# Optimization experiments

Hardware: AMD Instinct MI355X
Metric: run time of the kernel (lower is better)

The kernel has to match this reference:

```python
import math
import jax
import jax.numpy as jnp
from jax import lax

D_MODEL = 1024
BATCH = 2
SEQ = 8192
DEPTH = 2

GRID_W = 64
CTX_LEN = 256
EPS = 1e-6
F32 = jnp.float32

F_GROUPS = 4
F_GROUP_DIM = D_MODEL // 16
F_WIDTH = F_GROUPS * F_GROUP_DIM
DA_HEADS = 4
DA_QK_DIM = D_MODEL // 16
DA_V_DIM = 2 * DA_QK_DIM
DA_QK_WIDTH = DA_HEADS * 2 * DA_QK_DIM
DA_WIDTH = DA_HEADS * DA_V_DIM
ATT_SCALE = DA_QK_DIM ** -0.5
QBLOCK = 128
ROPE_BASE = 10000.0
CV_WIDTH = D_MODEL // 4
CONV_TAPS = 31
POOL_WINDOWS = (2, 4, 8, 16)
P_GROUP_DIM = D_MODEL // 16
P_WIDTH = len(POOL_WINDOWS) * P_GROUP_DIM
N_BRANCH = 4
D_FF = ((8 * D_MODEL // 3 + 127) // 128) * 128
FFN_TAPS = 3

OFF_F = 0
OFF_Q = OFF_F + F_WIDTH
OFF_K = OFF_Q + DA_QK_WIDTH
OFF_V = OFF_K + DA_QK_WIDTH
OFF_C = OFF_V + DA_WIDTH
OFF_P = OFF_C + 2 * CV_WIDTH
OFF_G = OFF_P + P_WIDTH
IN_WIDTH = OFF_G + N_BRANCH * D_MODEL


def rmsnorm(x, g):
    xf = x.astype(F32)
    y = xf * lax.rsqrt(jnp.mean(xf * xf, axis=-1, keepdims=True) + EPS)
    return (y * g.astype(F32)).astype(x.dtype)


def layernorm(x, g, b):
    xf = x.astype(F32)
    mu = jnp.mean(xf, axis=-1, keepdims=True)
    var = jnp.mean(jnp.square(xf - mu), axis=-1, keepdims=True)
    return ((xf - mu) * lax.rsqrt(var + EPS) * g.astype(F32) + b.astype(F32)).astype(x.dtype)


def dwconv(x, w, b):
    taps = w.shape[0]
    pad = (taps - 1) // 2
    y = lax.conv_general_dilated(x, w[:, None, :].astype(x.dtype), (1,), [(pad, taps - 1 - pad)],
                                 dimension_numbers=('NWC', 'WIO', 'NWC'),
                                 feature_group_count=x.shape[-1])
    return y + b


def axial_tables(rows, dtype):
    nf = DA_QK_DIM // 4
    inv = ROPE_BASE ** (-jnp.arange(nf, dtype=F32) / nf)
    r = jnp.repeat(jnp.arange(rows, dtype=F32), GRID_W)
    col = jnp.tile(jnp.arange(GRID_W, dtype=F32), rows)
    ar = r[:, None] * inv
    ac = col[:, None] * inv
    sh = (rows * GRID_W, 1, 1, nf)
    return (jnp.cos(ar).reshape(sh).astype(dtype), jnp.sin(ar).reshape(sh).astype(dtype),
            jnp.cos(ac).reshape(sh).astype(dtype), jnp.sin(ac).reshape(sh).astype(dtype))


def rot_half(x, cos, sin):
    m = x.shape[-1] // 2
    x1, x2 = x[..., :m], x[..., m:]
    return jnp.concatenate([x1 * cos - x2 * sin, x2 * cos + x1 * sin], axis=-1)


def axial_rope(x, rope):
    cos_r, sin_r, cos_c, sin_c = rope
    n = x.shape[-1] // 2
    return jnp.concatenate([rot_half(x[..., :n], cos_r, sin_r), rot_half(x[..., n:], cos_c, sin_c)], axis=-1)


def diff_attention(q, k, v, lam):
    b, lq = q.shape[0], q.shape[1]
    nb = lq // QBLOCK
    qb = (q * ATT_SCALE).reshape(b, nb, QBLOCK, DA_HEADS, 2, DA_QK_DIM).swapaxes(0, 1)

    def block(qi):
        s = jnp.einsum('bqhmd,bkhmd->bhmqk', qi, k).astype(F32)
        pr = jax.nn.softmax(s, axis=-1)
        w = pr[:, :, 0] - lam * pr[:, :, 1]
        return jnp.einsum('bhqk,bkhd->bqhd', w.astype(v.dtype), v)

    o = lax.map(block, qb)
    return o.swapaxes(0, 1).reshape(b, lq, DA_HEADS, DA_V_DIM)


def fourier_mix(u):
    b, l, _ = u.shape
    ug = u.astype(F32).reshape(b, l, F_GROUPS, F_GROUP_DIM)
    y = jnp.real(jnp.fft.fft2(ug, axes=(1, 3), norm='ortho'))
    return y.reshape(b, l, F_WIDTH).astype(u.dtype)


def conformer_conv(u, dw_w, dw_b, ln_g, ln_b):
    a, gt = jnp.split(u, 2, axis=-1)
    z = a * jax.nn.sigmoid(gt)
    z = dwconv(z, dw_w, dw_b)
    z = layernorm(z, ln_g, ln_b)
    return jax.nn.silu(z)


def multiscale_pool(u, pool_w, pool_scale):
    b, l, _ = u.shape
    uf = u.astype(F32)
    csum = jnp.concatenate([jnp.zeros((b, 1, P_WIDTH), F32), jnp.cumsum(uf, axis=1)], axis=1)
    t = jnp.arange(l)
    means = []
    for g, win in enumerate(POOL_WINDOWS):
        lo = jnp.clip(t - win // 2, 0, l - 1)
        hi = jnp.clip(t + win - win // 2 - 1, 0, l - 1)
        cs = csum[..., g * P_GROUP_DIM:(g + 1) * P_GROUP_DIM]
        cnt = (hi - lo + 1).astype(F32)[None, :, None]
        means.append((cs[:, hi + 1] - cs[:, lo]) / cnt)
    d = (jnp.concatenate(means, axis=-1) - uf).astype(u.dtype)
    d = d.reshape(b, l, len(POOL_WINDOWS), P_GROUP_DIM)
    y = jnp.einsum('blgc,gcd->blgd', d, pool_w).reshape(b, l, P_WIDTH)
    return y * pool_scale


def token_mixer(p, k_ctx, v_ctx, rope, lam, lam_init, subln_g, conv_dw_w, conv_dw_b, conv_ln_g, conv_ln_b,
                pool_w, pool_scale, wo_f, wo_a, wo_c, wo_p, w_out):
    b, l, _ = p.shape
    u_f = p[..., OFF_F:OFF_Q]
    q = p[..., OFF_Q:OFF_K].reshape(b, l, DA_HEADS, 2, DA_QK_DIM)
    k = p[..., OFF_K:OFF_V].reshape(b, l, DA_HEADS, 2, DA_QK_DIM)
    v = p[..., OFF_V:OFF_C].reshape(b, l, DA_HEADS, DA_V_DIM)
    u_c = p[..., OFF_C:OFF_P]
    u_p = p[..., OFF_P:OFF_G]
    gates = jax.nn.sigmoid(p[..., OFF_G:].astype(F32)).astype(p.dtype).reshape(b, l, N_BRANCH, D_MODEL)
    if rope is None:
        keys, vals = k, v
    else:
        q = axial_rope(q, rope)
        keys = jnp.concatenate([k_ctx, axial_rope(k, rope)], axis=1)
        vals = jnp.concatenate([v_ctx, v], axis=1)
    o_a = diff_attention(q, keys, vals, lam)
    o_a = (rmsnorm(o_a, subln_g) * (1.0 - lam_init)).reshape(b, l, DA_WIDTH)
    y = (gates[:, :, 0] * (fourier_mix(u_f) @ wo_f)
         + gates[:, :, 1] * (o_a @ wo_a)
         + gates[:, :, 2] * (conformer_conv(u_c, conv_dw_w, conv_dw_b, conv_ln_g, conv_ln_b) @ wo_c)
         + gates[:, :, 3] * (multiscale_pool(u_p, pool_w, pool_scale) @ wo_p))
    return y @ w_out


def conv_ffn(h, w_up, dw_w, dw_b, w_down):
    val, gt = jnp.split(h @ w_up, 2, axis=-1)
    gt = jax.nn.gelu(dwconv(gt, dw_w, dw_b), approximate=False)
    return (val * gt) @ w_down


def setup_inputs(seed: int = 0) -> dict:
    key = jax.random.key(seed)
    ks = jax.random.split(key, 30)

    def nrm(i, shape, s):
        return jax.random.normal(ks[i], shape, F32) * s

    L, D = DEPTH, D_MODEL
    return {
        "x": nrm(0, (BATCH, SEQ, D), 1.0),
        "c": nrm(1, (BATCH, D), 1.0),
        "ctx": nrm(2, (BATCH, CTX_LEN, D), 1.0),
        "c_ctx": nrm(3, (D,), 1.0),
        "norm1_g": 1.0 + nrm(4, (L, D), 0.02),
        "norm2_g": 1.0 + nrm(5, (L, D), 0.02),
        "ada_w": nrm(6, (L, D, 6 * D), 0.5 * D ** -0.5),
        "ada_b": nrm(7, (L, 6 * D), 0.02),
        "w_in": nrm(8, (L, D, IN_WIDTH), D ** -0.5),
        "lam_q1": nrm(9, (L, DA_QK_DIM), 0.1),
        "lam_k1": nrm(10, (L, DA_QK_DIM), 0.1),
        "lam_q2": nrm(11, (L, DA_QK_DIM), 0.1),
        "lam_k2": nrm(12, (L, DA_QK_DIM), 0.1),
        "subln_g": 1.0 + nrm(13, (L, DA_V_DIM), 0.02),
        "conv_dw_w": nrm(14, (L, CONV_TAPS, CV_WIDTH), CONV_TAPS ** -0.5),
        "conv_dw_b": nrm(15, (L, CV_WIDTH), 0.02),
        "conv_ln_g": 1.0 + nrm(16, (L, CV_WIDTH), 0.02),
        "conv_ln_b": nrm(17, (L, CV_WIDTH), 0.02),
        "pool_w": nrm(18, (L, len(POOL_WINDOWS), P_GROUP_DIM, P_GROUP_DIM), P_GROUP_DIM ** -0.5),
        "pool_scale": 1.0 + nrm(19, (L, P_WIDTH), 0.02),
        "wo_f": nrm(20, (L, F_WIDTH, D), F_WIDTH ** -0.5),
        "wo_a": nrm(21, (L, DA_WIDTH, D), DA_WIDTH ** -0.5),
        "wo_c": nrm(22, (L, CV_WIDTH, D), CV_WIDTH ** -0.5),
        "wo_p": nrm(23, (L, P_WIDTH, D), P_WIDTH ** -0.5),
        "w_out": nrm(24, (L, D, D), D ** -0.5),
        "w_up": nrm(25, (L, D, 2 * D_FF), D ** -0.5),
        "ffn_dw_w": nrm(26, (L, FFN_TAPS, D_FF), FFN_TAPS ** -0.5),
        "ffn_dw_b": nrm(27, (L, D_FF), 0.02),
        "w_down": nrm(28, (L, D_FF, D), D_FF ** -0.5),
        "final_g": 1.0 + nrm(29, (D,), 0.02),
    }


def reference(x, c, ctx, c_ctx, norm1_g, norm2_g, ada_w, ada_b, w_in, lam_q1, lam_k1, lam_q2, lam_k2,
              subln_g, conv_dw_w, conv_dw_b, conv_ln_g, conv_ln_b, pool_w, pool_scale, wo_f, wo_a, wo_c,
              wo_p, w_out, w_up, ffn_dw_w, ffn_dw_b, w_down, final_g):
    b = x.shape[0]
    n_ctx = ctx.shape[1]
    rows = x.shape[1] // GRID_W
    rope = axial_tables(rows, x.dtype)
    for l in range(DEPTH):
        last = l == DEPTH - 1
        lam_init = 0.8 - 0.6 * math.exp(-0.3 * l)
        lam = (jnp.exp(jnp.sum(lam_q1[l].astype(F32) * lam_k1[l].astype(F32)))
               - jnp.exp(jnp.sum(lam_q2[l].astype(F32) * lam_k2[l].astype(F32))) + lam_init)
        mod_x = (jax.nn.silu(c) @ ada_w[l] + ada_b[l])[:, None, :]
        mod_c = (jax.nn.silu(c_ctx) @ ada_w[l] + ada_b[l])[None, None, :]
        sh1, sc1, g1, sh2, sc2, g2 = jnp.split(mod_x, 6, axis=-1)
        csh1, csc1, cg1, csh2, csc2, cg2 = jnp.split(mod_c, 6, axis=-1)

        hc = rmsnorm(ctx, norm1_g[l]) * (1.0 + csc1) + csh1
        if last:
            kv_c = hc @ w_in[l][:, OFF_K:OFF_C]
        else:
            pc = hc @ w_in[l]
            kv_c = pc[..., OFF_K:OFF_C]
        k_c = kv_c[..., :DA_QK_WIDTH].reshape(b, n_ctx, DA_HEADS, 2, DA_QK_DIM)
        v_c = kv_c[..., DA_QK_WIDTH:].reshape(b, n_ctx, DA_HEADS, DA_V_DIM)

        hx = rmsnorm(x, norm1_g[l]) * (1.0 + sc1) + sh1
        x = x + g1 * token_mixer(hx @ w_in[l], k_c, v_c, rope, lam, lam_init, subln_g[l], conv_dw_w[l],
                                 conv_dw_b[l], conv_ln_g[l], conv_ln_b[l], pool_w[l], pool_scale[l],
                                 wo_f[l], wo_a[l], wo_c[l], wo_p[l], w_out[l])
        hx2 = rmsnorm(x, norm2_g[l]) * (1.0 + sc2) + sh2
        x = x + g2 * conv_ffn(hx2, w_up[l], ffn_dw_w[l], ffn_dw_b[l], w_down[l])

        if not last:
            ctx = ctx + cg1 * token_mixer(pc, None, None, None, lam, lam_init, subln_g[l], conv_dw_w[l],
                                          conv_dw_b[l], conv_ln_g[l], conv_ln_b[l], pool_w[l], pool_scale[l],
                                          wo_f[l], wo_a[l], wo_c[l], wo_p[l], w_out[l])
            hc2 = rmsnorm(ctx, norm2_g[l]) * (1.0 + csc2) + csh2
            ctx = ctx + cg2 * conv_ffn(hc2, w_up[l], ffn_dw_w[l], ffn_dw_b[l], w_down[l])
    return rmsnorm(x, final_g)
```

## Files before the change

### kernel.hip

```cpp
#include <hip/hip_runtime.h>
#include <cstdio>
#include <cstdint>

#define LAS __attribute__((address_space(3)))
#define GAS __attribute__((address_space(1)))
typedef unsigned short bf16_t;
typedef short bf16x8 __attribute__((ext_vector_type(8)));
typedef short s16x4 __attribute__((ext_vector_type(4)));
typedef float f32x2 __attribute__((ext_vector_type(2)));
typedef float f32x4 __attribute__((ext_vector_type(4)));
typedef float f32x16 __attribute__((ext_vector_type(16)));
typedef unsigned u32x2 __attribute__((ext_vector_type(2)));
typedef unsigned u32x4 __attribute__((ext_vector_type(4)));

#ifndef ATT_V
#define ATT_V 2
#endif
#ifndef MK_N_LAUNCHES
#define MK_N_LAUNCHES 1
#endif

constexpr int DM = 1024, SEQ = 8192, NBATCH = 2, CTXL = 256;
constexpr int ML = NBATCH * SEQ;
constexpr int MC = NBATCH * CTXL;
// ... 211 lines not shown
                for (int m = mh; m < mh + 2; ++m) { const int rr = ai * 128 + m * 16 + rl, t = t0 + rr; const bf16_t* gp = GT + (size_t)(R0 + rr) * 2816 + col;
                    gm[m] = (u32x4){0u, 0u, 0u, 0u}; gq[m] = (u32x4){0u, 0u, 0u, 0u}; g0[m] = *(const u32x4*)gp;
                    if (t > 0) gm[m] = *(const u32x4*)(gp - 2816);
                    if (t < L - 1) gq[m] = *(const u32x4*)(gp + 2816); }
                asm volatile("" ::: "memory");
#pragma unroll
                for (int m = mh; m < mh + 2; ++m) { const int rr = ai * 128 + m * 16 + rl;
                    f32x4 o[2];
#pragma unroll
                    for (int n = 0; n < 2; ++n) { f32x4 c;
#pragma unroll
                        for (int j = 0; j < 4; ++j) { const int e = 4 * n + j; const unsigned wm = gm[m][e >> 1], wz = g0[m][e >> 1], wp = gq[m][e >> 1];
                            const float xm = (e & 1) ? __uint_as_float(wm & 0xffff0000u) : __uint_as_float(wm << 16), xz = (e & 1) ? __uint_as_float(wz & 0xffff0000u) : __uint_as_float(wz << 16),
                                        xp = (e & 1) ? __uint_as_float(wp & 0xffff0000u) : __uint_as_float(wp << 16);
                            c[j] = w0[n][j] * xm + w1[n][j] * xz + w2[n][j] * xp + bb[n][j]; }
                        const f32x2 ga = gelu_pk((f32x2){c[0], c[1]}), gb = gelu_pk((f32x2){c[2], c[3]});
                        const f32x4 v = acc[ai][bj][m][n]; o[n] = (f32x4){v[0] * ga.x, v[1] * ga.y, v[2] * gb.x, v[3] * gb.y}; }
                    *(u32x4*)(H + (size_t)(R0 + rr) * 2816 + col) = pack8(o[0], o[1]); }
                asm volatile("" ::: "memory");
              }
            }
        }
    }
};

struct EpiBranch {
    static constexpr bool PERM = true, AFTER_DRAIN = false, RESCALE = true;
    const unsigned char* G; bf16_t* Y;
    __device__ __forceinline__ void rescale(f32x4 (&acc)[2][2][4][2], const Unit& u, int t, int wr, int wc, int fr, int fq) const {
        const int bp = (t == 4) ? 0 : (t == 12) ? 1 : 2;
        const __amdgpu_buffer_rsrc_t rs = __builtin_amdgcn_make_buffer_rsrc((void*)G, 0, MT * 4096, 0x00020000);
        const int voff = (u.pm * 256 + wr * 64 + fr) * 4096 + u.pn * 256 + wc * 32 + 8 * fq;
#pragma unroll
        for (int ai = 0; ai < 2; ++ai)
#pragma unroll
            for (int m = 0; m < 4; ++m) {
#pragma unroll
                for (int bj = 0; bj < 2; ++bj) { const int so = (ai * 128 + m * 16) * 4096 + bj * 128 + bp * 1024;
                    const u32x2 p = __builtin_bit_cast(u32x2, __builtin_amdgcn_raw_buffer_load_b64(rs, voff, so, 0)), q = __builtin_bit_cast(u32x2, __builtin_amdgcn_raw_buffer_load_b64(rs, voff, so + 1024, 0));
#pragma unroll
                    for (int n = 0; n < 2; ++n) { const unsigned pw = n ? p.y : p.x, qw = n ? q.y : q.x;
#pragma unroll
                        for (int j = 0; j < 4; ++j) acc[ai][bj][m][n][j] *= (float)((pw >> (8 * j)) & 255u) * __builtin_amdgcn_rcpf((float)((qw >> (8 * j)) & 255u)); } }
                asm volatile("" ::: "memory"); }
    }
    __device__ __forceinline__ void operator()(const f32x4 (&acc)[2][2][4][2], const Unit& u, int wr, int wc, int fr, int fq) const {
        const int row0 = u.pm * 256 + wr * 64 + fr, col0 = u.pn * 256 + wc * 32 + 8 * fq;
#pragma unroll
        for (int ai = 0; ai < 2; ++ai)
#pragma unroll
            for (int m = 0; m < 4; ++m)
#pragma unroll
                for (int bj = 0; bj < 2; ++bj) { const size_t r = (size_t)(row0 + ai * 128 + m * 16); const u32x2 p = *(const u32x2*)(G + r * 4096 + 3072 + col0 + bj * 128);
                    f32x4 o[2];
#pragma unroll
                    for (int n = 0; n < 2; ++n) { const unsigned pw = n ? p.y : p.x;
#pragma unroll
                        for (int j = 0; j < 4; ++j) o[n][j] = acc[ai][bj][m][n][j] * ((float)((pw >> (8 * j)) & 255u) * (1.0f / 255.0f)); }
                    *(u32x4*)(Y + r * 1024 + col0 + bj * 128) = pack8(o[0], o[1]); }
    }
};


struct SplitKOrder {
    int nsl, ksl, G, c;
    __device__ __forceinline__ bool next(int i, Unit& u) const { const int L = i * G + c; if (L >= 8 * nsl) return false; u.pm = (L >> 2) & 1; u.pn = L & 3; u.sl = L >> 3; u.ko = u.sl * ksl; return true; }
    __device__ __forceinline__ void a_ready(const Unit&) const {}
    __device__ __forceinline__ void done(const Unit&) const {}
};
struct EpiSlab {
    static constexpr bool PERM = false, AFTER_DRAIN = false, RESCALE = false;
    float* slab;
    __device__ __forceinline__ void operator()(const f32x4 (&acc)[2][2][4][2], const Unit& u, int wr, int wc, int fr, int fq) const {
        float* o = slab + (size_t)u.sl * 512 * 1024 + (size_t)(u.pm * 256 + wr * 64 + fr) * 1024 + u.pn * 256 + wc * 32 + 4 * fq;
#pragma unroll
        for (int ai = 0; ai < 2; ++ai)
#pragma unroll
            for (int m = 0; m < 4; ++m)
#pragma unroll
                for (int bj = 0; bj < 2; ++bj)
#pragma unroll
                    for (int n = 0; n < 2; ++n) *(f32x4*)(o + (size_t)(ai * 128 + m * 16) * 1024 + bj * 128 + n * 16) = acc[ai][bj][m][n];
    }
};
template <class Epi, class Sched, bool ALIGN_EPI = false, bool SP2 = false>
__device__ __forceinline__ void gemm_phase(PG8_LAS unsigned char* lds, const Gemm g, const Sched& S, const Epi& E, const int tid) {
    const int wid = __builtin_amdgcn_readfirstlane(tid >> 6), lane = tid & 63, wr = wid >> 2, wc = wid & 3, fr = lane & 15, fq = lane >> 4;
    const int K = g.ld ? g.ld : g.K  , nt = g.K / BK;
    unsigned voffA[2], voffB[2];
#pragma unroll
    for (int i = 0; i < 2; ++i) { int R, C; stage_rc(tid * 16 + i * 8192, R, C); const int Rb = Epi::PERM ? ((R & ~31) + perm32(R & 31)) : R;
        voffA[i] = (unsigned)(R * K + C) * 2u; voffB[i] = (unsigned)(Rb * K + C) * 2u; }
    const size_t kstep = (size_t)(BK * 2);
    const size_t hstep = (size_t)HALF * K * 2;
    const size_t tstep = 2 * hstep;
    const unsigned ldsw = (unsigned)wid * 1024u;
    const int aoff = lds_byte(wr * 64 + fr, fq * 8), boff = lds_byte(wc * 32 + fr, fq * 8);
#define PG8_SA(b, h) (((b) * 2 + (h)) * HTB)
#define PG8_SB(b, h) ((4 + (b) * 2 + (h)) * HTB)
#define PG8_STAGE(bufoff, gbase, voff) do { _Pragma("unroll") for (int _i = 0; _i < 2; ++_i) \
        __builtin_amdgcn_global_load_lds((const unsigned*)((const char*)(gbase) + (voff)[_i]), (PG8_LAS unsigned*)(lds + (bufoff) + ldsw + _i * 8192), 16, 0, 0); } while (0)
#define PG8_LDA(dst, b, h) do { _Pragma("unroll") for (int m = 0; m < 4; ++m) _Pragma("unroll") for (int k = 0; k < 2; ++k) dst[m][k] = *(const PG8_LAS bf16x8*)(lds + PG8_SA(b, h) + aoff + m * 2048 + k * 1024); } while (0)
#define PG8_LDB(dst, b, h) do { _Pragma("unroll") for (int n = 0; n < 2; ++n) _Pragma("unroll") for (int k = 0; k < 2; ++k) dst[n][k] = *(const PG8_LAS bf16x8*)(lds + PG8_SB(b, h) + boff + n * 2048 + k * 1024); } while (0)
#define PG8_MMA(ai, bj, At, Bt) do { __builtin_amdgcn_s_setprio(1); _Pragma("unroll") for (int m = 0; m < 4; ++m) _Pragma("unroll") for (int n = 0; n < 2; ++n) _Pragma("unroll") for (int k = 0; k < 2; ++k) \
        acc[ai][bj][m][n] = __builtin_amdgcn_mfma_f32_16x16x32_bf16(Bt[n][k], At[m][k], acc[ai][bj][m][n], 0, 0, 0); __builtin_amdgcn_s_setprio(0); } while (0)
#define PG8_WAIT_V(n) asm volatile("s_waitcnt vmcnt(" #n ")" ::: "memory")
#define PG8_WAIT_L(n) asm volatile("s_waitcnt lgkmcnt(" #n ")" ::: "memory")
#define PG8_BAR __builtin_amdgcn_s_barrier()
#define PG8_SCHED __builtin_amdgcn_sched_barrier(0)
    Unit cur, nxt; int ui = 0;
    if (!S.next(0, cur)) return;
    f32x4 acc[2][2][4][2];
#pragma unroll
    for (int a = 0; a < 2; ++a)
#pragma unroll
        for (int b = 0; b < 2; ++b)
#pragma unroll
            for (int m = 0; m < 4; ++m)
#pragma unroll
                for (int n = 0; n < 2; ++n) acc[a][b][m][n] = (f32x4){0.f, 0.f, 0.f, 0.f};
    bf16x8 At[4][2], B0[2][2], B1[2][2];
    const char* cA = (const char*)g.A + (size_t)cur.pm * tstep + (size_t)cur.ko * 2; const char* cB = (const char*)g.Bt + (size_t)cur.pn * tstep + (size_t)cur.ko * 2;
    S.a_ready(cur);
    if constexpr (SP2) {
        PG8_STAGE(PG8_SB(0, 0), cB, voffB); PG8_STAGE(PG8_SB(0, 1), cB + hstep, voffB); PG8_STAGE(PG8_SA(0, 0), cA, voffA); PG8_STAGE(PG8_SA(0, 1), cA + hstep, voffA);
        if (wr == 1) PG8_BAR;
        PG8_WAIT_V(2); PG8_BAR;
        PG8_STAGE(PG8_SB(1, 0), cB + kstep, voffB); PG8_STAGE(PG8_SA(1, 0), cA + kstep, voffA); PG8_STAGE(PG8_SB(1, 1), cB + hstep + kstep, voffB);
        PG8_WAIT_V(6); PG8_BAR;
    } else {
        PG8_STAGE(PG8_SB(0, 0), cB, voffB); PG8_STAGE(PG8_SA(0, 0), cA, voffA); PG8_STAGE(PG8_SB(0, 1), cB + hstep, voffB); PG8_STAGE(PG8_SA(0, 1), cA + hstep, voffA);
        if (wr == 1) PG8_BAR;
        PG8_WAIT_V(4); PG8_BAR;
        PG8_STAGE(PG8_SB(1, 0), cB + kstep, voffB); PG8_STAGE(PG8_SA(1, 0), cA + kstep, voffA); PG8_STAGE(PG8_SB(1, 1), cB + hstep + kstep, voffB);
        PG8_WAIT_V(6); PG8_BAR;
    }
    for (;;) {
        const bool has_next = S.next(ui + 1, nxt);
        const char* nA = has_next ? (const char*)g.A + (size_t)nxt.pm * tstep + (size_t)nxt.ko * 2 : cA; const char* nB = has_next ? (const char*)g.Bt + (size_t)nxt.pn * tstep + (size_t)nxt.ko * 2 : cB;
        for (int t = 0; t < nt; t += 2) {
            if constexpr (Epi::RESCALE) { if (t == 4 || t == 12 || t == 16) E.rescale(acc, cur, t, wr, wc, fr, fq); }
            const bool last = (t == nt - 2);
            const char* a1 = cA + (size_t)(t + 1) * kstep;
            const char* a2 = last ? nA : cA + (size_t)(t + 2) * kstep; const char* b2 = last ? nB : cB + (size_t)(t + 2) * kstep;
            const char* a3 = a2 + kstep; const char* b3 = b2 + kstep;
            if (last && has_next) S.a_ready(nxt);
            if constexpr (SP2) {
            PG8_LDB(B0, 0, 0); PG8_LDB(B1, 0, 1); PG8_SCHED; PG8_LDA(At, 0, 0); PG8_STAGE(PG8_SA(1, 1), a1 + hstep, voffA);
            PG8_WAIT_V(8); PG8_WAIT_L(0); PG8_BAR; PG8_MMA(0, 0, At, B0); PG8_MMA(0, 1, At, B1); PG8_BAR; PG8_SCHED;
            PG8_LDA(At, 0, 1); PG8_STAGE(PG8_SB(0, 0), b2, voffB); PG8_STAGE(PG8_SB(0, 1), b2 + hstep, voffB); PG8_STAGE(PG8_SA(0, 0), a2, voffA);
            PG8_WAIT_V(8); PG8_WAIT_L(0); PG8_BAR; PG8_MMA(1, 0, At, B0); PG8_MMA(1, 1, At, B1); PG8_BAR; PG8_SCHED;
            PG8_LDB(B0, 1, 0); PG8_LDB(B1, 1, 1); PG8_SCHED; PG8_LDA(At, 1, 0); PG8_STAGE(PG8_SA(0, 1), a2 + hstep, voffA);
            PG8_WAIT_V(8); PG8_WAIT_L(0); PG8_BAR; PG8_MMA(0, 0, At, B0); PG8_MMA(0, 1, At, B1); PG8_BAR; PG8_SCHED;
            PG8_LDA(At, 1, 1); PG8_STAGE(PG8_SB(1, 0), b3, voffB); PG8_STAGE(PG8_SB(1, 1), b3 + hstep, voffB); PG8_STAGE(PG8_SA(1, 0), a3, voffA);
            PG8_WAIT_V(8); PG8_WAIT_L(0); PG8_BAR; PG8_MMA(1, 0, At, B0); PG8_MMA(1, 1, At, B1); PG8_BAR; PG8_SCHED;
            } else {
            PG8_LDB(B0, 0, 0); PG8_SCHED; PG8_LDA(At, 0, 0); PG8_STAGE(PG8_SA(1, 1), a1 + hstep, voffA);
            PG8_WAIT_L(8); PG8_BAR; PG8_WAIT_L(0); PG8_MMA(0, 0, At, B0); PG8_BAR; PG8_SCHED;
            PG8_LDB(B1, 0, 1); PG8_STAGE(PG8_SB(0, 0), b2, voffB);
            PG8_BAR; PG8_WAIT_L(0); PG8_MMA(0, 1, At, B1); PG8_BAR;
            PG8_LDA(At, 0, 1); PG8_STAGE(PG8_SA(0, 0), a2, voffA);
            PG8_BAR; PG8_WAIT_L(0); PG8_MMA(1, 0, At, B0); PG8_BAR; PG8_SCHED;
            PG8_STAGE(PG8_SB(0, 1), b2 + hstep, voffB);
            PG8_WAIT_V(6); PG8_BAR; PG8_MMA(1, 1, At, B1); PG8_BAR;
            PG8_LDB(B0, 1, 0); PG8_SCHED; PG8_LDA(At, 1, 0); PG8_STAGE(PG8_SA(0, 1), a2 + hstep, voffA);
            PG8_WAIT_L(8); PG8_BAR; PG8_WAIT_L(0); PG8_MMA(0, 0, At, B0); PG8_BAR; PG8_SCHED;
// ... 717 lines not shown
        for (int ks = 0; ks < 8; ++ks) { float bv[8];
#pragma unroll
            for (int j = 0; j < 8; ++j) { const int k = 16 * ks + 8 * hi + j, m = 32 * tc + r32; float s2, c2; sincospif((float)((m * (k & 63)) & 63) * (1.0f / 32.0f), &s2, &c2); bv[j] = (k < 64) ? c2 : s2; }
            const bf16x8 ax = *(const LAS bf16x8*)(Zt + SWZ(32 * tr + r32, (16 * ks + 8 * hi) * 2)); y = __builtin_amdgcn_mfma_f32_32x32x16_bf16(ax, pack_bf8(bv), y, 0, 0, 0); }
#pragma unroll
        for (int r = 0; r < 16; ++r) { const int k = 64 * kc + 32 * tr + crow_(r, hi); ACAT[(size_t)(ML + b * CTXL + k) * KCAT + g * 64 + 32 * tc + r32] = (bf16_t)(pk2(y[r] * (1.0f / 128.0f), 0.f) & 0xffffu); } }
    __syncthreads();
}

__device__ __forceinline__ void conv_item(int item, const bf16_t* ZG, const float* cw  , const float* cb, const float* lng, const float* lnb, bf16_t* ACAT, LAS unsigned char* lds, int tid, int wave, int lane) {
    const int row0 = item * 64; const bool lat = row0 < ML; const int s0 = lat ? (row0 & ~(SEQ - 1)) : (ML + ((row0 - ML) & ~(CTXL - 1))), s1 = s0 + (lat ? SEQ : CTXL);
    LAS float* zt = (LAS float*)lds;
#pragma unroll
    for (int i = 0; i < 6; ++i) { const int q = tid + 512 * i; if (q < 94 * 32) { const int rr = q >> 5, c8 = (q & 31) * 8, gr = row0 - 15 + rr;
        u32x4 v = {0u, 0u, 0u, 0u}; if (gr >= s0 && gr < s1) v = *(const u32x4*)(ZG + (size_t)gr * 256 + c8);
        *(LAS f32x4*)(zt + rr * 256 + c8) = (f32x4){bf2f(v.x & 0xffffu), __uint_as_float(v.x & 0xffff0000u), bf2f(v.y & 0xffffu), __uint_as_float(v.y & 0xffff0000u)};
        *(LAS f32x4*)(zt + rr * 256 + c8 + 4) = (f32x4){bf2f(v.z & 0xffffu), __uint_as_float(v.z & 0xffff0000u), bf2f(v.w & 0xffffu), __uint_as_float(v.w & 0xffff0000u)}; } }
    const int c = tid & 255, half = tid >> 8;
    float w[31];
#pragma unroll
    for (int t = 0; t < 31; ++t) w[t] = cw[t * 256 + c];
    float acc[32]; const float bias = cb[c];
    __syncthreads();
#pragma unroll
    for (int r0 = 0; r0 < 32; r0 += 4) { float v[34];
#pragma unroll
        for (int i = 0; i < 34; ++i) v[i] = zt[(half * 32 + r0 + i) * 256 + c];
        float a0 = bias, a1 = bias, a2 = bias, a3 = bias;
#pragma unroll
        for (int t = 0; t < 31; ++t) { a0 += w[t] * v[t]; a1 += w[t] * v[t + 1]; a2 += w[t] * v[t + 2]; a3 += w[t] * v[t + 3]; }
        acc[r0] = a0; acc[r0 + 1] = a1; acc[r0 + 2] = a2; acc[r0 + 3] = a3; }
    __syncthreads();
#pragma unroll
    for (int r = 0; r < 32; ++r) zt[(half * 32 + r) * 256 + c] = acc[r];
    __syncthreads();
    const f32x4 gg = *(const f32x4*)(lng + 4 * lane), bb = *(const f32x4*)(lnb + 4 * lane);
#pragma unroll
    for (int i = 0; i < 8; ++i) { const int r = wave * 8 + i; const f32x4 v = *(const LAS f32x4*)(zt + r * 256 + 4 * lane);
        const float mu = wave_sum((v.x + v.y) + (v.z + v.w)) * (1.0f / 256.0f); const f32x4 d = v - mu;
        const float var = wave_sum((d.x * d.x + d.y * d.y) + (d.z * d.z + d.w * d.w)) * (1.0f / 256.0f); const float rs = 1.0f / sqrtf(var + EPS);
        f32x4 o = d * rs * gg + bb; o.x *= sigm(o.x); o.y *= sigm(o.y); o.z *= sigm(o.z); o.w *= sigm(o.w);
        u32x2 pw; pw.x = pk2(o.x, o.y); pw.y = pk2(o.z, o.w); *(u32x2*)(ACAT + (size_t)(row0 + r) * KCAT + 768 + 4 * lane) = pw; }
    __syncthreads();
}
__device__ __forceinline__ void pool_phase(const bf16_t* UP, const float* pw  , const float* psc, bf16_t* ACAT, int nitems, int first, LAS unsigned char* lds, int G, int tid, int wave, int lane) {
    const int g = wave >> 1, tc = wave & 1, r32 = lane & 31, hi = lane >> 5;
    bf16x8 bw[4];
#pragma unroll
    for (int ks = 0; ks < 4; ++ks) { float v[8];
#pragma unroll
        for (int j = 0; j < 8; ++j) v[j] = pw[g * 4096 + (16 * ks + 8 * hi + j) * 64 + 32 * tc + r32];
        bw[ks] = pack_bf8(v); }
    const float osc = psc[g * 64 + 32 * tc + r32];
    LAS float* ut = (LAS float*)lds;
    LAS unsigned char* dt = lds + 81920;
    for (int item = first; item < nitems; item += G) {
        const int row0 = item * 64; const bool lat = row0 < ML; const int s0 = lat ? (row0 & ~(SEQ - 1)) : (ML + ((row0 - ML) & ~(CTXL - 1))), L = lat ? SEQ : CTXL, s1 = s0 + L;
#pragma unroll
        for (int i = 0; i < 5; ++i) { const int q = tid + 512 * i, rr = q >> 5, c8 = (q & 31) * 8, gr = row0 - 8 + rr;
            u32x4 v = {0u, 0u, 0u, 0u}; if (gr >= s0 && gr < s1) v = *(const u32x4*)(UP + (size_t)gr * 256 + c8);
            *(LAS f32x4*)(ut + rr * 256 + c8) = (f32x4){bf2f(v.x & 0xffffu), __uint_as_float(v.x & 0xffff0000u), bf2f(v.y & 0xffffu), __uint_as_float(v.y & 0xffff0000u)};
            *(LAS f32x4*)(ut + rr * 256 + c8 + 4) = (f32x4){bf2f(v.z & 0xffffu), __uint_as_float(v.z & 0xffff0000u), bf2f(v.w & 0xffffu), __uint_as_float(v.w & 0xffff0000u)}; }
        __syncthreads();
#pragma unroll
        for (int i = 0; i < 4; ++i) { const int q = tid + 512 * i, lr = q >> 5, c8 = (q & 31) * 8, gg = c8 >> 6, hw = 1 << gg, tt = row0 + lr - s0;
            f32x4 sa = {0.f, 0.f, 0.f, 0.f}, sb = {0.f, 0.f, 0.f, 0.f};
            for (int o = -hw; o < hw; ++o) { sa += *(const LAS f32x4*)(ut + (lr + 8 + o) * 256 + c8); sb += *(const LAS f32x4*)(ut + (lr + 8 + o) * 256 + c8 + 4); }
            const int lo = tt - hw < 0 ? 0 : tt - hw, hh = tt + hw - 1 > L - 1 ? L - 1 : tt + hw - 1; const float inv = 1.0f / (float)(hh - lo + 1);
            const f32x4 ua = *(const LAS f32x4*)(ut + (lr + 8) * 256 + c8), ub = *(const LAS f32x4*)(ut + (lr + 8) * 256 + c8 + 4);
            const f32x4 da = sa * inv - ua, db = sb * inv - ub;
            u32x4 w; w.x = pk2(da.x, da.y); w.y = pk2(da.z, da.w); w.z = pk2(db.x, db.y); w.w = pk2(db.z, db.w);
            *(LAS u32x4*)(dt + lr * 512 + ((((c8 >> 3) ^ (lr & 7)) << 4))) = w; }
        __syncthreads();
#pragma unroll
        for (int rt = 0; rt < 2; ++rt) { f32x16 y = {};
#pragma unroll
            for (int ks = 0; ks < 4; ++ks) { const int row = 32 * rt + r32, ch = (g * 64 + 16 * ks + 8 * hi) >> 3;
                const bf16x8 ax = *(const LAS bf16x8*)(dt + row * 512 + ((ch ^ (row & 7)) << 4)); y = __builtin_amdgcn_mfma_f32_32x32x16_bf16(ax, bw[ks], y, 0, 0, 0); }
#pragma unroll
            for (int r = 0; r < 16; ++r) ACAT[(size_t)(row0 + 32 * rt + crow_(r, hi)) * KCAT + 1024 + g * 64 + 32 * tc + r32] = (bf16_t)(pk2(y[r] * osc, 0.f) & 0xffffu); }
        __syncthreads();
    }
}
constexpr int NPHASE = 22;
struct Args { const float* in[30]; float* out; unsigned char* ws; int ph_lo, ph_hi, li, pad; };
__global__ void __launch_bounds__(512, 2) __attribute__((amdgpu_waves_per_eu(2, 2))) fwd_kernel(Args args) {
    extern __shared__ __attribute__((aligned(16))) unsigned char lds[];
    LAS unsigned char* L = (LAS unsigned char*)lds;
    volatile LAS unsigned* MISC = (volatile LAS unsigned*)(L + MISC_OFF);
    const int tid0 = threadIdx.x; const int wave0 = __builtin_amdgcn_readfirstlane(tid0 >> 6);
    const int G = gridDim.x, bx0 = blockIdx.x, vcu0 = (G % 8 == 0) ? (bx0 % 8) * (G / 8) + bx0 / 8 : bx0;
    const int NGW = G * 8;
    gu32* ctl = (gu32*)(args.ws + WS_CTL);
    for (int u = tid0; u < (LDS_BYTES - LDSCTL_OFF) / 4; u += 512) ((LAS unsigned*)(L + LDSCTL_OFF))[u] = 0u;
    __syncthreads();
    volatile LAS unsigned long long* PT = (volatile LAS unsigned long long*)(L + PT_OFF);
    if (tid0 < 32) PT[tid0] = ((const __attribute__((address_space(4))) unsigned long long*)__builtin_amdgcn_kernarg_segment_ptr())[tid0];
    __syncthreads();
#define FRESH() int tid, vcu = vcu0, bx = bx0; asm volatile("v_mbcnt_lo_u32_b32 %0, -1, 0\n\tv_mbcnt_hi_u32_b32 %0, -1, %0" : "=v"(tid)); tid += wave0 * 64; asm volatile("" : "+v"(tid), "+s"(vcu), "+s"(bx)); const int lane = tid & 63, wave = __builtin_amdgcn_readfirstlane(tid >> 6), gw = vcu * 8 + wave; (void)lane; (void)gw; (void)bx; \
    LAS float* scr = (LAS float*)(L + wave * 16384); (void)scr;
#define PTR(i) ((const float*)(const GAS float*)ldptr(PT, (i)))
#define OUTP ((float*)(GAS float*)ldptr(PT, 30))
#define WSP ((unsigned char*)(GAS unsigned char*)ldptr(PT, 31))
    XcdBarrier bar; bar.bar = (unsigned*)(ctl + CW_BAR) + args.li * XCD_BAR_WORDS; bar.x = 0; bar.st = nullptr;
    if (MK_N_LAUNCHES != NPHASE) bar = xcd_barrier_post((unsigned*)(ctl + CW_BAR) + args.li * XCD_BAR_WORDS, MISC + 8);
#define GRID_BAR() do { if (MK_N_LAUNCHES == NPHASE) { if (tid0 == 0) __hip_atomic_store(ctl + CW_TMO, 0xBADBA0u, RLX_AGENT); } else { xcd_barrier(bar); } } while (0)
    const int lo = args.ph_lo, hi = args.ph_hi;
#ifndef PHASE_MASK
#define PHASE_MASK 0xFFF
#endif
#ifndef ATTM
#define ATTM 3
#endif
#ifndef X1REP
#define X1REP 0
#endif
#ifndef X1M
#define X1M 31
#endif
#define PH_EN(kind) ((PHASE_MASK >> (kind)) & 1)
#ifndef REP_MASK
#define REP_MASK 0
#endif
#define NREP(kind) (((REP_MASK >> (kind)) & 1) ? 2 : 1)
#define IN(k) (lo <= (k) && (k) < hi)
#define BOTH(k) (IN(k) && IN((k) + 1))
#define WSRC(S, l) WSrc S; S.w_in = PTR(8) + (size_t)(l) * 1024 * NIN; S.wo_f = PTR(20) + (size_t)(l) * 256 * 1024; S.wo_a = PTR(21) + (size_t)(l) * 512 * 1024; \
    S.wo_c = PTR(22) + (size_t)(l) * 256 * 1024; S.wo_p = PTR(23) + (size_t)(l) * 256 * 1024; S.w_out = PTR(24) + (size_t)(l) * 1024 * 1024; \
    S.w_up = PTR(25) + (size_t)(l) * 1024 * 2 * DFF; S.w_down = PTR(28) + (size_t)(l) * DFF * 1024;
#define ws WSP
#define MOD ((float*)(WSP + WS_MOD))
#define ROPE ((float*)(WSP + WS_ROPE))
#define TW ((f32x2*)(WSP + WS_TW))
#define XC ((float*)(WSP + WS_XC))
#define HX ((bf16_t*)(WSP + WS_HX))
#define FA ((f32x2*)(WSP + WS_FA))
#define Qb ((bf16_t*)(WSP + WS_Q))
#define Kb ((bf16_t*)(WSP + WS_K))
#define Vb ((bf16_t*)(WSP + WS_V))
#define Yb ((bf16_t*)(WSP + WS_Y))
#define Gb (WSP + WS_G)
#define ACAT ((bf16_t*)(WSP + WS_ACAT))
#define UF ((bf16_t*)(WSP + WS_UF))
#define ZG ((bf16_t*)(WSP + WS_ZG))
#define UP ((bf16_t*)(WSP + WS_UP))
#define GT ((bf16_t*)(WSP + WS_GT))
#define Hb ((bf16_t*)(WSP + WS_H))

    for (int rep = 0; rep < NREP(0); ++rep) if (PH_EN(0) && IN(0)) { FRESH();
        mod_phase(PTR(1), PTR(3), PTR(6), PTR(7), MOD, L, vcu, G, tid, wave, lane);
        tables_phase(ROPE, TW, vcu * 512 + tid, G * 512);
        for (int i = vcu * 512 + tid; i < MC * DM / 4; i += G * 512) ((f32x4*)XC)[i] = ((const f32x4*)PTR(2))[i];
        WSRC(S0, 0); convert_A(S0, ws, scr, gw, NGW, lane); convert_B(S0, ws, scr, gw, NGW, lane);
        if (BOTH(0)) GRID_BAR();
    }
#pragma nounroll
    for (int l = 0; l < 2; ++l) {
        const int pb = 1 + 10 * l;
#define mod (MOD + l * 3 * 6144)
#define xl ((l == 0) ? PTR(0) : (const float*)OUTP)
#define xc ((l == 0) ? PTR(2) : (const float*)XC)
        const int Mact = (l == 0) ? MT : ML;
        for (int rep = 0; rep < NREP(1); ++rep) if (PH_EN(1) && IN(pb)) { FRESH(); if (l == 0) norm_phase(xl, xc, MT, PTR(4) + l * DM, mod, 0, 1024, HX, gw, NGW, lane);
            else norm_phase(xl, xc, MT, PTR(4) + l * DM, mod, 0, 1024, HX, gw, NGW, lane, (const float*)Gb, 11, MOD + 2 * 6144 + 5120, XC);
            if (BOTH(pb)) GRID_BAR(); }
        for (int rep = 0; rep < NREP(2); ++rep) if (PH_EN(2) && IN(pb + 1)) { FRESH();
            pg8::Gemm g{HX, (const bf16_t*)(ws + WS_WA), MT, NIN, 1024}; pg8::StaticOrder S; S.init(MT, NIN, G, bx);
            pg8::EpiIn E{UF, ZG, UP, Qb, Kb, Vb, Gb, ROPE};
            pg8::gemm_phase<pg8::EpiIn, pg8::StaticOrder, true, true>(L, g, S, E, tid);
            if (BOTH(pb + 1)) GRID_BAR();
        }
        for (int rep = 0; rep < NREP(3); ++rep) if (PH_EN(3) && IN(pb + 2)) { FRESH();
            for (int r1 = 0; r1 < ((X1REP & 1) ? 2 : 1); ++r1) if (X1M & 1) fft1_phase(UF, TW, (unsigned*)FA, L, vcu, G, tid, wave, lane);
            for (int r1 = 0; r1 < ((X1REP & 2) ? 2 : 1); ++r1) if (X1M & 2) for (int it = vcu; it < Mact / 64; it += G) conv_item(it, ZG, PTR(14) + l * 31 * 256, PTR(15) + l * 256, PTR(16) + l * 256, PTR(17) + l * 256, ACAT, L, tid, wave, lane);
            for (int r1 = 0; r1 < ((X1REP & 4) ? 2 : 1); ++r1) if (X1M & 4) pool_phase(UP, PTR(18) + l * 4 * 4096, PTR(19) + l * 256, ACAT, Mact / 64, (vcu + 248) % G, L, G, tid, wave, lane);
            if ((X1M & 8) && l == 0) for (int it = (vcu + 224) % G; it < 32; it += G) ctxdft_item(it, UF, ACAT, L, tid, wave, lane);
            WSRC(S1, 1);
            for (int r1 = 0; r1 < ((X1REP & 16) ? 2 : 1); ++r1) if (!(X1M & 16)) {} else if (l == 0) convert_A(S1, ws, scr, gw, NGW, lane); else convert_B(S1, ws, scr, gw, NGW, lane);
            if (BOTH(pb + 2)) GRID_BAR();
        }
        for (int rep = 0; rep < NREP(4); ++rep) if (PH_EN(4) && IN(pb + 3)) { FRESH();
            if (ATTM & 1) fft2_phase((const unsigned*)FA, ACAT, L, vcu, G, tid, wave, lane);
            const float lam_init = (l == 0) ? 0.2f : 0.35550906759096926f;
            const float d1 = wave_sum(PTR(9)[l * 64 + lane] * PTR(10)[l * 64 + lane]), d2 = wave_sum(PTR(11)[l * 64 + lane] * PTR(12)[l * 64 + lane]);
            const float lam = __builtin_bit_cast(float, __builtin_amdgcn_readfirstlane(__builtin_bit_cast(int, expf(d1) - expf(d2) + lam_init)));
            const int nun = 512 + (l == 0 ? 16 : 0);
            if (ATTM & 2) for (int u = vcu; u < nun; u += G) {
                int b, h, row0, nkeys;
                if (u < 512) { const int x = (u & 255) >> 5, qb = (u & 31) + 32 * (u >> 8); b = x >> 2; h = x & 3; row0 = b * SEQ + qb * 128; nkeys = KVL; }
                else { const int v = u - 512; b = v >> 3; h = (v >> 1) & 3; row0 = ML + b * CTXL + (v & 1) * 128; nkeys = CTXL; }
#if ATT_V == 2
                att2::attn_unit<0>(Qb + (size_t)row0 * 512 + h * 128,
#else
                att::attn_unit<0>(Qb + (size_t)row0 * 512 + h * 128,
#endif
                               Kb + (size_t)b * KVL * 512 + h * 128, Vb + (size_t)b * KVL * 512 + h * 128, nkeys,
                               ACAT + (size_t)row0 * KCAT + 256 + h * 128, lam, 1.0f - lam_init, PTR(13) + l * 128, (char*)lds, tid);
            }
#if defined(ATT_PROBE)
            int tid2 = tid, vcu2 = vcu; asm volatile("" : "+v"(tid2), "+s"(vcu2));
            for (int u = vcu2; u < 512; u += G) {
                const int x = (u & 255) >> 5, qb = (u & 31) + 32 * (u >> 8), b = x >> 2, h = x & 3, row0 = b * SEQ + qb * 128;
                att2::attn_unit<ATT_PROBE>(Qb + (size_t)row0 * 512 + h * 128, Kb + (size_t)b * KVL * 512 + h * 128, Vb + (size_t)b * KVL * 512 + h * 128, KVL,
                               Hb + (size_t)row0 * KCAT + 256 + h * 128, lam, 1.0f - lam_init, PTR(13) + l * 128, (char*)lds, tid2);
            }
#endif
            if (BOTH(pb + 3)) GRID_BAR();
        }
        for (int rep = 0; rep < NREP(5); ++rep) if (PH_EN(5) && IN(pb + 4)) { FRESH();
            pg8::Gemm g{ACAT, (const bf16_t*)(ws + WS_WCAT), Mact, 1024, KCAT}; pg8::StaticOrder S; S.init(Mact, 1024, G, bx);
            pg8::EpiBranch E{Gb, Yb};
            pg8::gemm_phase<pg8::EpiBranch, pg8::StaticOrder, true, true>(L, g, S, E, tid);
            if (BOTH(pb + 4)) GRID_BAR();
        }
        for (int rep = 0; rep < (l == 0 ? NREP(6) : 1); ++rep) if (PH_EN(6) && IN(pb + 5)) { FRESH();
            pg8::Gemm g{Yb, (const bf16_t*)(ws + WS_WOUT), ML, 1024, 1024}; pg8::StaticOrder S; S.init(ML, 1024, G, bx);
            pg8::EpiRes E{xl, xc, OUTP, XC, mod, 2048};
            pg8::gemm_phase<pg8::EpiRes, pg8::StaticOrder, true, true>(L, g, S, E, tid);
            if (l == 0) {
                pg8::Gemm gc{Yb + (size_t)ML * 1024, (const bf16_t*)(ws + WS_WOUT), MC, 1024, 256, 1024}; pg8::SplitKOrder Sc{4, 256, G, bx};
                pg8::EpiSlab Ec{(float*)Gb};
                pg8::gemm_phase<pg8::EpiSlab, pg8::SplitKOrder, true, true>(L, gc, Sc, Ec, tid);
            }
            if (BOTH(pb + 5)) GRID_BAR();
        }
        for (int rep = 0; rep < NREP(7); ++rep) if (PH_EN(7) && IN(pb + 6)) { FRESH(); if (l == 0) norm_phase(OUTP, XC, Mact, PTR(5) + l * DM, mod, 3072, 4096, HX, gw, NGW, lane, (const float*)Gb, 4, mod + 2 * 6144 + 2048, XC);
            else norm_phase(OUTP, XC, Mact, PTR(5) + l * DM, mod, 3072, 4096, HX, gw, NGW, lane);
            if (BOTH(pb + 6)) GRID_BAR(); }
        for (int rep = 0; rep < NREP(8); ++rep) if (PH_EN(8) && IN(pb + 7)) { FRESH();
            pg8::Gemm g{HX, (const bf16_t*)(ws + WS_WUPG), Mact, DFF, 1024}; pg8::StaticOrder S; S.init(Mact, DFF, G, bx);
            pg8::EpiBf E{GT, DFF};
            pg8::gemm_phase<pg8::EpiBf, pg8::StaticOrder, true, true>(L, g, S, E, tid);
            if (BOTH(pb + 7)) GRID_BAR();
        }
        for (int rep = 0; rep < NREP(9); ++rep) if (PH_EN(9) && IN(pb + 8)) { FRESH();
            pg8::Gemm g{HX, (const bf16_t*)(ws + WS_WUPV), Mact, DFF, 1024}; pg8::StaticOrder S; S.init(Mact, DFF, G, bx);
            pg8::EpiVal E{GT, Hb, PTR(26) + l * 3 * DFF, PTR(27) + l * DFF};
            pg8::gemm_phase<pg8::EpiVal, pg8::StaticOrder, true, true>(L, g, S, E, tid);
            if (BOTH(pb + 8)) GRID_BAR();
        }
        if (PH_EN(10) && IN(pb + 9)) { FRESH();
            pg8::Gemm g{Hb, (const bf16_t*)(ws + WS_WDN), ML, 1024, DFF}; pg8::StaticOrder S; S.init(ML, 1024, G, bx);
            pg8::EpiRes E{OUTP, XC, OUTP, XC, mod, 5120};
            pg8::gemm_phase<pg8::EpiRes, pg8::StaticOrder, true, true>(L, g, S, E, tid);
            if (l == 0) {
                pg8::Gemm gc{Hb + (size_t)ML * DFF, (const bf16_t*)(ws + WS_WDN), MC, 1024, 256, DFF}; pg8::SplitKOrder Sc{11, 256, G, bx};
                pg8::EpiSlab Ec{(float*)Gb};
                pg8::gemm_phase<pg8::EpiSlab, pg8::SplitKOrder, true, true>(L, gc, Sc, Ec, tid);
            }
            if (BOTH(pb + 9)) GRID_BAR();
        }
    }
    if (PH_EN(11) && IN(21)) { FRESH(); final_norm_phase(OUTP, PTR(29), gw, NGW, lane); }
#undef IN
#undef BOTH
#undef mod
#undef xl
#undef xc
#undef ws
#undef MOD
#undef ROPE
#undef TW
#undef XC
#undef HX
#undef FA
#undef Qb
#undef Kb
#undef Vb
#undef Yb
#undef Gb
#undef ACAT
#undef UF
#undef ZG
#undef UP
#undef GT
#undef Hb
#undef PTR
#undef OUTP
#undef WSP
}

extern "C" void kernel_launch(void* const* d_in, const int* in_sizes, int n_in, void* d_out, int out_size, void* d_ws, size_t ws_size, hipStream_t stream) {
    static int grid = 0;
    if (grid == 0) {
        if (n_in != 30 || in_sizes[0] != ML * DM || out_size != ML * DM || ws_size < WS_END) {
            fprintf(stderr, "kernel_launch: unexpected shapes: n_in %d in0 %d out %d ws %zu (need >= %zu)\n", n_in, n_in > 0 ? in_sizes[0] : -1, out_size, ws_size, (size_t)WS_END); grid = -1; return; }
        int dev = 0, cus = 0, per_cu = 0;
        if (hipGetDevice(&dev) != hipSuccess || hipDeviceGetAttribute(&cus, hipDeviceAttributeMultiprocessorCount, dev) != hipSuccess) { grid = -1; return; }
        if (hipFuncSetAttribute((const void*)fwd_kernel, hipFuncAttributeMaxDynamicSharedMemorySize, LDS_BYTES) != hipSuccess) { fprintf(stderr, "kernel_launch: hipFuncSetAttribute failed\n"); grid = -1; return; }
        if (hipOccupancyMaxActiveBlocksPerMultiprocessor(&per_cu, (const void*)fwd_kernel, 512, LDS_BYTES) != hipSuccess || per_cu < 1) {
            fprintf(stderr, "kernel_launch: occupancy query reports %d blocks per CU\n", per_cu); (void)hipGetLastError(); grid = -1; return; }
        grid = cus;
    }
// ... 12 lines not shown
```

Measured before the change: 2.735 ms.

## Move context attention earlier and split context branch GEMM into per-branch slabs

Context-token differential attention for layer 0 now runs in the earlier mixer phase alongside conv/pool/DFT work instead of in the attention phase. The context branch-projection GEMM is computed in the attention phase as split-K per-branch fp32 slabs, and a new combine step applies the per-channel gates and writes the bf16 result. The main branch GEMM then covers only the latent rows. The goal is to fill idle blocks with the small context work and shorten the tail of the big branch GEMM. In exchange it adds an extra fp32 slab round-trip through the UF buffer, and correctness depends on UF being free at that point.

```diff
diff --git a/kernel.hip b/kernel.hip
--- a/kernel.hip
+++ b/kernel.hip
@@ -317,6 +317,13 @@
 #pragma unroll
                     for (int n = 0; n < 2; ++n) *(f32x4*)(o + (size_t)(ai * 128 + m * 16) * 1024 + bj * 128 + n * 16) = acc[ai][bj][m][n];
     }
+};
+
+struct BranchSliceOrder {
+    int G, c;
+    __device__ __forceinline__ bool next(int i, Unit& u) const { const int L = i * G + c; if (L >= 40) return false; u.pm = (L >> 2) & 1; u.pn = L & 3; u.sl = L >> 3; u.ko = u.sl * 256; return true; }
+    __device__ __forceinline__ void a_ready(const Unit&) const {}
+    __device__ __forceinline__ void done(const Unit&) const {}
 };
 template <class Epi, class Sched, bool ALIGN_EPI = false, bool SP2 = false>
 __device__ __forceinline__ void gemm_phase(PG8_LAS unsigned char* lds, const Gemm g, const Sched& S, const Epi& E, const int tid) {
@@ -1200,6 +1207,19 @@
         __syncthreads();
     }
 }
+
+__device__ __forceinline__ void ctx_gate_combine(const float* slab, const unsigned char* Gc  , bf16_t* Yc, int gw, int NGW, int lane) {
+    for (int r = gw; r < MC; r += NGW) {
+#pragma unroll
+        for (int j = 0; j < 4; ++j) { const int col = 4 * lane + 256 * j; f32x4 y = {0.f, 0.f, 0.f, 0.f};
+#pragma unroll
+            for (int sl = 0; sl < 5; ++sl) { const int b = sl == 0 ? 0 : sl <= 2 ? 1 : sl - 1;
+                const f32x4 p = *(const f32x4*)(slab + (size_t)sl * 512 * 1024 + (size_t)r * 1024 + col); const unsigned q = *(const unsigned*)(Gc + (size_t)r * 4096 + b * 1024 + col);
+                y[0] += p[0] * (float)(q & 255u); y[1] += p[1] * (float)((q >> 8) & 255u); y[2] += p[2] * (float)((q >> 16) & 255u); y[3] += p[3] * (float)(q >> 24); }
+            y = y * (1.0f / 255.0f);
+            u32x2 w; w.x = pk2(y[0], y[1]); w.y = pk2(y[2], y[3]); *(u32x2*)(Yc + (size_t)r * 1024 + col) = w; }
+    }
+}
 constexpr int NPHASE = 22;
 struct Args { const float* in[30]; float* out; unsigned char* ws; int ph_lo, ph_hi, li, pad; };
 __global__ void __launch_bounds__(512, 2) __attribute__((amdgpu_waves_per_eu(2, 2))) fwd_kernel(Args args) {
@@ -1293,6 +1313,14 @@
             for (int r1 = 0; r1 < ((X1REP & 2) ? 2 : 1); ++r1) if (X1M & 2) for (int it = vcu; it < Mact / 64; it += G) conv_item(it, ZG, PTR(14) + l * 31 * 256, PTR(15) + l * 256, PTR(16) + l * 256, PTR(17) + l * 256, ACAT, L, tid, wave, lane);
             for (int r1 = 0; r1 < ((X1REP & 4) ? 2 : 1); ++r1) if (X1M & 4) pool_phase(UP, PTR(18) + l * 4 * 4096, PTR(19) + l * 256, ACAT, Mact / 64, (vcu + 248) % G, L, G, tid, wave, lane);
             if ((X1M & 8) && l == 0) for (int it = (vcu + 224) % G; it < 32; it += G) ctxdft_item(it, UF, ACAT, L, tid, wave, lane);
+            if (l == 0) {
+                const float lam_init = 0.2f;
+                const float d1 = wave_sum(PTR(9)[lane] * PTR(10)[lane]), d2 = wave_sum(PTR(11)[lane] * PTR(12)[lane]);
+                const float lam = __builtin_bit_cast(float, __builtin_amdgcn_readfirstlane(__builtin_bit_cast(int, expf(d1) - expf(d2) + lam_init)));
+                for (int v = (vcu + 200) % G; v < 16; v += G) { const int b = v >> 3, h = (v >> 1) & 3, row0 = ML + b * CTXL + (v & 1) * 128;
+                    att2::attn_unit<0>(Qb + (size_t)row0 * 512 + h * 128, Kb + (size_t)b * KVL * 512 + h * 128, Vb + (size_t)b * KVL * 512 + h * 128, CTXL,
+                                       ACAT + (size_t)row0 * KCAT + 256 + h * 128, lam, 1.0f - lam_init, PTR(13), (char*)lds, tid); }
+            }
             WSRC(S1, 1);
             for (int r1 = 0; r1 < ((X1REP & 16) ? 2 : 1); ++r1) if (!(X1M & 16)) {} else if (l == 0) convert_A(S1, ws, scr, gw, NGW, lane); else convert_B(S1, ws, scr, gw, NGW, lane);
             if (BOTH(pb + 2)) GRID_BAR();
@@ -1302,7 +1330,7 @@
             const float lam_init = (l == 0) ? 0.2f : 0.35550906759096926f;
             const float d1 = wave_sum(PTR(9)[l * 64 + lane] * PTR(10)[l * 64 + lane]), d2 = wave_sum(PTR(11)[l * 64 + lane] * PTR(12)[l * 64 + lane]);
             const float lam = __builtin_bit_cast(float, __builtin_amdgcn_readfirstlane(__builtin_bit_cast(int, expf(d1) - expf(d2) + lam_init)));
-            const int nun = 512 + (l == 0 ? 16 : 0);
+            const int nun = 512;
             if (ATTM & 2) for (int u = vcu; u < nun; u += G) {
                 int b, h, row0, nkeys;
                 if (u < 512) { const int x = (u & 255) >> 5, qb = (u & 31) + 32 * (u >> 8); b = x >> 2; h = x & 3; row0 = b * SEQ + qb * 128; nkeys = KVL; }
@@ -1315,6 +1343,11 @@
                                Kb + (size_t)b * KVL * 512 + h * 128, Vb + (size_t)b * KVL * 512 + h * 128, nkeys,
                                ACAT + (size_t)row0 * KCAT + 256 + h * 128, lam, 1.0f - lam_init, PTR(13) + l * 128, (char*)lds, tid);
             }
+            if (l == 0) {
+                pg8::Gemm gc{ACAT + (size_t)ML * KCAT, (const bf16_t*)(ws + WS_WCAT), MC, 1024, 256, KCAT}; pg8::BranchSliceOrder Sc{G, bx};
+                pg8::EpiSlab Ec{(float*)UF};
+                pg8::gemm_phase<pg8::EpiSlab, pg8::BranchSliceOrder, true, true>(L, gc, Sc, Ec, tid);
+            }
 #if defined(ATT_PROBE)
             int tid2 = tid, vcu2 = vcu; asm volatile("" : "+v"(tid2), "+s"(vcu2));
             for (int u = vcu2; u < 512; u += G) {
@@ -1326,7 +1359,8 @@
             if (BOTH(pb + 3)) GRID_BAR();
         }
         for (int rep = 0; rep < NREP(5); ++rep) if (PH_EN(5) && IN(pb + 4)) { FRESH();
-            pg8::Gemm g{ACAT, (const bf16_t*)(ws + WS_WCAT), Mact, 1024, KCAT}; pg8::StaticOrder S; S.init(Mact, 1024, G, bx);
+            if (l == 0) ctx_gate_combine((const float*)UF, Gb + (size_t)ML * 4096, Yb + (size_t)ML * 1024, gw, NGW, lane);
+            pg8::Gemm g{ACAT, (const bf16_t*)(ws + WS_WCAT), ML, 1024, KCAT}; pg8::StaticOrder S; S.init(ML, 1024, G, bx);
             pg8::EpiBranch E{Gb, Yb};
             pg8::gemm_phase<pg8::EpiBranch, pg8::StaticOrder, true, true>(L, g, S, E, tid);
             if (BOTH(pb + 4)) GRID_BAR();
```

Result: no change. 2.720 ms (-0.5%).
